# Optimization experiments

Measured on AMD Instinct MI355X. Metric: run time of the kernel, lower is better.

The kernel has to match this reference:

```python
"""Two-layer interleaved hybrid trunk for a chunk-causal streaming encoder.

Layer i uses token mixer (i mod 2):
  mixer 0: differential attention (Diff-Transformer) with rotary positions and a
           block-causal chunk mask (CHUNK = 64 frames),
  mixer 1: Conformer convolution module (pointwise+GLU -> causal depthwise conv
           width 31 -> LayerNorm over channels -> swish -> pointwise).
Every layer is followed by a dense SwiGLU FFN. Each sub-layer uses DeepNorm
post-normalisation: x <- LayerNorm(alpha * x + sublayer(x)).

Input  x: (BATCH, SEQ, D_MODEL) float32
Output  : (BATCH, SEQ, D_MODEL)
"""
import math
import jax, jax.numpy as jnp
from jax import lax

D_MODEL = 1024
BATCH = 4
SEQ = 8192
DEPTH = 2

CHUNK = 64
N_MIXERS = 2
N_ATTN_LAYERS = (DEPTH + 1) // 2
N_CONV_LAYERS = DEPTH // 2
N_HEADS = 8
HEAD_DIM = 64
V_DIM = 2 * HEAD_DIM
ROPE_THETA = 10000.0
Q_BLOCK = 128
CONV_WIDTH = 31
D_FF = -(-(8 * D_MODEL) // (3 * 256)) * 256
LN_EPS = 1e-5
DEEPNORM_ALPHA = (2.0 * DEPTH) ** 0.25
DEEPNORM_BETA = (8.0 * DEPTH) ** -0.25
MASK_VALUE = -1e30


def layer_norm(x, g, b):
    xf = x.astype(jnp.float32)
    mu = jnp.mean(xf, axis=-1, keepdims=True)
    var = jnp.mean(jnp.square(xf - mu), axis=-1, keepdims=True)
    y = (xf - mu) * lax.rsqrt(var + LN_EPS)
    return (y * g.astype(jnp.float32) + b.astype(jnp.float32)).astype(x.dtype)


def rms_norm(x, g):
    xf = x.astype(jnp.float32)
    y = xf * lax.rsqrt(jnp.mean(jnp.square(xf), axis=-1, keepdims=True) + LN_EPS)
    return (y * g.astype(jnp.float32)).astype(x.dtype)


def rope_tables(seq_len, dim):
    pos = jnp.arange(seq_len, dtype=jnp.float32)
    inv_freq = ROPE_THETA ** (-jnp.arange(0, dim, 2, dtype=jnp.float32) / dim)
    ang = pos[:, None] * inv_freq[None, :]
    return jnp.cos(ang), jnp.sin(ang)


def apply_rope(x, cos, sin):
    half = x.shape[-1] // 2
    x1, x2 = x[..., :half], x[..., half:]
    c = cos[None, :, None, None, :].astype(x.dtype)
    s = sin[None, :, None, None, :].astype(x.dtype)
    return jnp.concatenate([x1 * c - x2 * s, x2 * c + x1 * s], axis=-1)


def diff_attention(x, w_qkv, w_o, lq1, lk1, lq2, lk2, subln_g, lambda_init):
    B, S, D = x.shape
    n_blocks = S // Q_BLOCK
    qkv = x @ w_qkv
    q, k, v = jnp.split(qkv, 3, axis=-1)
    q = q.reshape(B, S, N_HEADS, 2, HEAD_DIM)
    k = k.reshape(B, S, N_HEADS, 2, HEAD_DIM)
    v = v.reshape(B, S, N_HEADS, V_DIM).transpose(0, 2, 1, 3)
    cos, sin = rope_tables(S, HEAD_DIM)
    q = apply_rope(q, cos, sin) * (HEAD_DIM ** -0.5)
    k = apply_rope(k, cos, sin)
    q = q.transpose(0, 2, 3, 1, 4)
    k = k.transpose(0, 2, 3, 1, 4)
    q_blocks = jnp.moveaxis(q.reshape(B, N_HEADS, 2, n_blocks, Q_BLOCK, HEAD_DIM), 3, 0)

    lam = (jnp.exp(jnp.sum(lq1.astype(jnp.float32) * lk1.astype(jnp.float32)))
           - jnp.exp(jnp.sum(lq2.astype(jnp.float32) * lk2.astype(jnp.float32)))
           + lambda_init)
    key_chunk = jnp.arange(S) // CHUNK

    def block_fn(args):
        qb, blk = args
        s = jnp.einsum('bhmqd,bhmkd->bhmqk', qb, k).astype(jnp.float32)
        q_chunk = (blk * Q_BLOCK + jnp.arange(Q_BLOCK)) // CHUNK
        mask = key_chunk[None, :] <= q_chunk[:, None]
        s = jnp.where(mask[None, None, None], s, MASK_VALUE)
        p = jax.nn.softmax(s, axis=-1)
        attn = p[:, :, 0] - lam * p[:, :, 1]
        return jnp.einsum('bhqk,bhkv->bhqv', attn.astype(v.dtype), v)

    out = lax.map(block_fn, (q_blocks, jnp.arange(n_blocks)))
    out = out.transpose(1, 0, 3, 2, 4).reshape(B, S, N_HEADS, V_DIM)
    out = rms_norm(out, subln_g) * (1.0 - lambda_init)
    return out.reshape(B, S, N_HEADS * V_DIM) @ w_o


def conformer_conv(x, w_pw1, b_pw1, w_dw, b_dw, ln_g, ln_b, w_pw2, b_pw2):
    D = x.shape[-1]
    h = x @ w_pw1 + b_pw1
    a, gate = jnp.split(h, 2, axis=-1)
    h = a * jax.nn.sigmoid(gate)
    h = jnp.pad(h, ((0, 0), (CONV_WIDTH - 1, 0), (0, 0)))
    h = lax.conv_general_dilated(
        h, w_dw[:, None, :].astype(h.dtype), window_strides=(1,), padding='VALID',
        dimension_numbers=('NWC', 'WIO', 'NWC'), feature_group_count=D) + b_dw
    h = layer_norm(h, ln_g, ln_b)
    h = jax.nn.silu(h)
    return h @ w_pw2 + b_pw2


def swiglu_ffn(x, w_gate, w_up, w_down):
    return (jax.nn.silu(x @ w_gate) * (x @ w_up)) @ w_down


def setup_inputs(seed: int = 0) -> dict:
    key = jax.random.key(seed)
    ks = jax.random.split(key, 24)
    D = D_MODEL
    nrm = lambda k, shape, scale: jax.random.normal(k, shape, jnp.float32) * scale
    return {
        "x": nrm(ks[0], (BATCH, SEQ, D), 1.0),
        "attn_w_qkv": nrm(ks[1], (N_ATTN_LAYERS, D, 3 * D), D ** -0.5),
        "attn_w_o": nrm(ks[2], (N_ATTN_LAYERS, N_HEADS * V_DIM, D), DEEPNORM_BETA * D ** -0.5),
        "attn_lambda_q1": nrm(ks[3], (N_ATTN_LAYERS, HEAD_DIM), 0.1),
        "attn_lambda_k1": nrm(ks[4], (N_ATTN_LAYERS, HEAD_DIM), 0.1),
        "attn_lambda_q2": nrm(ks[5], (N_ATTN_LAYERS, HEAD_DIM), 0.1),
        "attn_lambda_k2": nrm(ks[6], (N_ATTN_LAYERS, HEAD_DIM), 0.1),
        "attn_subln_g": 1.0 + nrm(ks[7], (N_ATTN_LAYERS, V_DIM), 0.02),
        "conv_w_pw1": nrm(ks[8], (N_CONV_LAYERS, D, 2 * D), D ** -0.5),
        "conv_b_pw1": nrm(ks[9], (N_CONV_LAYERS, 2 * D), 0.02),
        "conv_w_dw": nrm(ks[10], (N_CONV_LAYERS, CONV_WIDTH, D), CONV_WIDTH ** -0.5),
        "conv_b_dw": nrm(ks[11], (N_CONV_LAYERS, D), 0.02),
        "conv_ln_g": 1.0 + nrm(ks[12], (N_CONV_LAYERS, D), 0.02),
        "conv_ln_b": nrm(ks[13], (N_CONV_LAYERS, D), 0.02),
        "conv_w_pw2": nrm(ks[14], (N_CONV_LAYERS, D, D), DEEPNORM_BETA * D ** -0.5),
        "conv_b_pw2": nrm(ks[15], (N_CONV_LAYERS, D), 0.02),
        "ffn_w_gate": nrm(ks[16], (DEPTH, D, D_FF), D ** -0.5),
        "ffn_w_up": nrm(ks[17], (DEPTH, D, D_FF), D ** -0.5),
        "ffn_w_down": nrm(ks[18], (DEPTH, D_FF, D), DEEPNORM_BETA * D_FF ** -0.5),
        "ln_g": 1.0 + nrm(ks[19], (DEPTH, 2, D), 0.02),
        "ln_b": nrm(ks[20], (DEPTH, 2, D), 0.02),
    }


def reference(x, attn_w_qkv, attn_w_o, attn_lambda_q1, attn_lambda_k1, attn_lambda_q2,
              attn_lambda_k2, attn_subln_g, conv_w_pw1, conv_b_pw1, conv_w_dw, conv_b_dw,
              conv_ln_g, conv_ln_b, conv_w_pw2, conv_b_pw2, ffn_w_gate, ffn_w_up,
              ffn_w_down, ln_g, ln_b):
    for i in range(DEPTH):
        j = i // N_MIXERS
        if i % N_MIXERS == 0:
            lambda_init = 0.8 - 0.6 * math.exp(-0.3 * i)
            y = diff_attention(x, attn_w_qkv[j], attn_w_o[j], attn_lambda_q1[j],
                               attn_lambda_k1[j], attn_lambda_q2[j], attn_lambda_k2[j],
                               attn_subln_g[j], lambda_init)
        else:
            y = conformer_conv(x, conv_w_pw1[j], conv_b_pw1[j], conv_w_dw[j], conv_b_dw[j],
                               conv_ln_g[j], conv_ln_b[j], conv_w_pw2[j], conv_b_pw2[j])
        x = layer_norm(DEEPNORM_ALPHA * x + y, ln_g[i, 0], ln_b[i, 0])
        f = swiglu_ffn(x, ffn_w_gate[i], ffn_w_up[i], ffn_w_down[i])
        x = layer_norm(DEEPNORM_ALPHA * x + f, ln_g[i, 1], ln_b[i, 1])
    return x
```

## Files before the change

### kernel.hip

```cpp
#include <hip/hip_runtime.h>
#include <hip/hip_cooperative_groups.h>
#include <cstdio>
#include <cstdint>
namespace cg = cooperative_groups;
namespace pg8 {
#define PG8_LAS __attribute__((address_space(3)))
typedef unsigned short bf16_t;
typedef short bf16x8 __attribute__((ext_vector_type(8)));
typedef float f32x4 __attribute__((ext_vector_type(4)));
typedef unsigned u32x4 __attribute__((ext_vector_type(4)));
constexpr int BM = 256, BK = 64, HALF = 128, HTB = HALF * BK * 2  , STAGE_BYTES = 8 * HTB, NXCD = 8, WGM = 8;

__host__ __device__ __forceinline__ int lds_byte(int r, int c) { const int st = (r >> 4) * 2 + (c >> 5), rr = r & 15, cc = c & 31, ob = rr * 64 + cc * 2; return st * 1024 + (ob ^ (((ob >> 9) & 1) << 5)); }
__host__ __device__ __forceinline__ void stage_rc(int b, int& R, int& C) { const int st = b / 1024, sb = b % 1024, swz = sb ^ (((sb >> 9) & 1) << 5); R = (st >> 1) * 16 + swz / 64; C = (st & 1) * 32 + (swz % 64) / 2; }
__host__ __device__ __forceinline__ int perm32(int rho) { const int n = rho >> 4, i = rho & 15; return 8 * (i >> 2) + 4 * n + (i & 3); }

struct Unit { int pm, pn; };
struct Gemm { const bf16_t* A; const bf16_t* Bt; int M, N, K; };

struct StaticOrder {
    int nM, nN, nwg, G, c;
    __host__ __device__ void init(int M, int N, int G_, int c_) { nM = M / BM; nN = N / BM; nwg = nM * nN; G = G_; c = c_; }
    __host__ __device__ bool next(int i, Unit& u) const {
        const long L = (long)i * G + c; if (L >= nwg) return false;
// ... 238 lines not shown
                for (int m = 0; m < 4; ++m)
#pragma unroll
                    for (int n = 0; n < 2; ++n) acc[a][b][m][n] = (f32x4){0.f, 0.f, 0.f, 0.f};
        cur = nxt; cA = nA; cB = nB; ++ui;
        if constexpr (ALIGN_EPI) { if (wr == 1) PG8_BAR; }
    }
    PG8_WAIT_V(0);
    if constexpr (!ALIGN_EPI) { if (wr == 0) PG8_BAR; }
    PG8_BAR;
    if constexpr (Epi::AFTER_DRAIN) { E.fused(acc, cur, wr, wc, fr, fq, lds, wid, lane); S.done(cur); }
#undef PG8_SA
#undef PG8_SB
#undef PG8_STAGE
#undef PG8_LDA
#undef PG8_LDB
#undef PG8_MMA
#undef PG8_WAIT_V
#undef PG8_WAIT_L
#undef PG8_BAR
#undef PG8_SCHED
}
}

namespace att {
#define ALAS __attribute__((address_space(3)))
typedef unsigned short bf16_t;
typedef short bf16x8 __attribute__((ext_vector_type(8)));
typedef short s16x4 __attribute__((ext_vector_type(4)));
typedef short v4i16_t __attribute__((ext_vector_type(4)));
typedef float f32x16 __attribute__((ext_vector_type(16)));
typedef float f32x4 __attribute__((ext_vector_type(4)));
typedef unsigned u32x4 __attribute__((ext_vector_type(4)));
constexpr int SEQ = 8192, PITCH = 1024;
constexpr int KBYTES = 8192, VBYTES = 16384, BUFB = KBYTES + VBYTES, WSF_OFF = 2 * BUFB, STG_OFF = WSF_OFF + 8 * 64 * 4, LDS_BYTES = STG_OFF + 8 * 8192;
__device__ __forceinline__ int crow(int r, int hi) { return (r & 3) + 8 * (r >> 2) + 4 * hi; }
__device__ __forceinline__ unsigned f2bf(float f) { unsigned u = __builtin_bit_cast(unsigned, f); return (u + 0x7fffu + ((u >> 16) & 1u)) >> 16; }
__device__ __forceinline__ s16x4 vtr(const ALAS unsigned char* p) { return __builtin_bit_cast(s16x4, __builtin_amdgcn_ds_read_tr16_b64_v4i16((ALAS v4i16_t*)p)); }
__device__ __forceinline__ float swapsum(float v) { auto rr = __builtin_amdgcn_permlane32_swap(__float_as_uint(v), __float_as_uint(v), false, false); return __uint_as_float(rr[0]) + __uint_as_float(rr[1]); }
__device__ __forceinline__ float swapmax(float v) { auto rr = __builtin_amdgcn_permlane32_swap(__float_as_uint(v), __float_as_uint(v), false, false); return fmaxf(__uint_as_float(rr[0]), __uint_as_float(rr[1])); }
#define ATT_GLDS(g, l) __builtin_amdgcn_global_load_lds((const unsigned*)(g), (ALAS unsigned*)(l), 16, 0, 0)
#define ATT_LWAIT() asm volatile("s_waitcnt lgkmcnt(0)" ::: "memory")

__device__ __forceinline__ void attn_unit(int b, int h, int qb, const bf16_t* Q, const bf16_t* K, const bf16_t* V, bf16_t* O, float* scr, ALAS unsigned char* shm, float lam, float outscale, const float* subg) {
    int tid_l = threadIdx.x; asm volatile("" : "+v"(tid_l));
    const int tid = tid_l, lane = tid & 63, r32 = lane & 31, hi = lane >> 5; const int wid = __builtin_amdgcn_readfirstlane(tid >> 6);
    const size_t rowbase = (size_t)b * SEQ; const int q0 = qb * 256;
    const int NT = 4 * qb + 4, cw = 4 * qb + (wid >> 1);
    const unsigned shm0 = (unsigned)(uintptr_t)shm;
    ALAS float* wsf = (ALAS float*)(shm + WSF_OFF) + wid * 64;
    float* myscr = scr + ((((rowbase + q0) >> 5) + wid) * 8 + h) * 4096;
    f32x16 o[4];
    for (int m = 0; m < 2; ++m) {
        const bf16_t* Qw = Q + (rowbase + q0 + wid * 32) * PITCH + h * 128 + m * 64;
        const bf16_t* ksrc = K + rowbase * PITCH + h * 128 + m * 64 + wid * 8;
        const bf16_t* vsrc = V + (rowbase + 16 * (wid & 3)) * PITCH + h * 128 + (wid >> 2) * 32;
        const unsigned koff = (unsigned)lane * (PITCH * 2), voff = (unsigned)(lane >> 2) * (PITCH * 2) + (unsigned)(lane & 3) * 16u;
        bf16x8 qr[4];
#pragma unroll
        for (int d0 = 0; d0 < 4; ++d0) qr[d0] = *(const bf16x8*)(Qw + (size_t)r32 * PITCH + d0 * 16 + hi * 8);
        float mhat = -1e30f, l = 0.f;
#pragma unroll
        for (int d0 = 0; d0 < 4; ++d0)
#pragma unroll
            for (int r = 0; r < 16; ++r) o[d0][r] = 0.f;
#define ATT_DMA(t, bufoff) do { const size_t go_ = (size_t)(t) * 64 * PITCH; pg8::glds_s(ksrc + go_, koff, shm0 + (unsigned)(bufoff) + (unsigned)wid * 1024u); \
            pg8::glds_s(vsrc + go_, voff, shm0 + (unsigned)(bufoff) + KBYTES + (unsigned)wid * 1024u); pg8::glds_s(vsrc + go_ + 64, voff, shm0 + (unsigned)(bufoff) + KBYTES + (unsigned)(wid + 8) * 1024u); } while (0)
        ATT_DMA(0, 0);
        for (int j = 0; j < NT; ++j) {
            asm volatile("s_waitcnt vmcnt(0)" ::: "memory");
            __syncthreads();
            const int bo = (j & 1) * BUFB;
            if (j + 1 < NT) ATT_DMA(j + 1, BUFB - bo);
            if (j <= cw) {
                const ALAS unsigned char* kb = shm + bo + hi * 1024 + r32 * 16;
                f32x16 p0, p1;
#pragma unroll
                for (int r = 0; r < 16; ++r) { p0[r] = 0.f; p1[r] = 0.f; }
#pragma unroll
                for (int d0 = 0; d0 < 4; ++d0) {
                    const bf16x8 b0 = *(const ALAS bf16x8*)(kb + d0 * 2048), b1 = *(const ALAS bf16x8*)(kb + d0 * 2048 + 512);
                    p0 = __builtin_amdgcn_mfma_f32_32x32x16_bf16(b0, qr[d0], p0, 0, 0, 0);
                    p1 = __builtin_amdgcn_mfma_f32_32x32x16_bf16(b1, qr[d0], p1, 0, 0, 0);
                }
                float rm = fmaxf(p0[0], p1[0]);
#pragma unroll
                for (int r = 1; r < 16; ++r) rm = fmaxf(rm, fmaxf(p0[r], p1[r]));
                rm = swapmax(rm);
                if (__any(rm > mhat + 8.0f)) {
                    const float mnew = fmaxf(mhat, rm), f = __builtin_amdgcn_exp2f(mhat - mnew); mhat = mnew; l *= f;
                    ATT_LWAIT();
                    if (hi == 0) wsf[r32] = f;
                    ATT_LWAIT();
#pragma unroll
                    for (int r = 0; r < 16; ++r) { const float fr_ = wsf[crow(r, hi)];
#pragma unroll
                        for (int d0 = 0; d0 < 4; ++d0) o[d0][r] *= fr_; }
                    ATT_LWAIT();
                }
                float sacc = 0.f;
#pragma unroll
                for (int r = 0; r < 16; ++r) { p0[r] = __builtin_amdgcn_exp2f(p0[r] - mhat); p1[r] = __builtin_amdgcn_exp2f(p1[r] - mhat); sacc += p0[r] + p1[r]; }
                l += sacc;
                bf16x8 pw[4];
#pragma unroll
                for (int ks = 0; ks < 4; ++ks) { u32x4 w;
#pragma unroll
                    for (int i = 0; i < 4; ++i) { const int r = 8 * (ks & 1) + 2 * i; const float a = (ks < 2) ? p0[r] : p1[r], c = (ks < 2) ? p0[r + 1] : p1[r + 1]; w[i] = pg8::cvt_pk_bf16(a, c); }
                    pw[ks] = __builtin_bit_cast(bf16x8, w); }
                const ALAS unsigned char* vp = shm + bo + KBYTES + ((lane >> 4) & 1) * 32 + (lane & 3) * 8 + (4 * hi + ((lane & 15) >> 2)) * 64;
#pragma unroll
                for (int d0 = 0; d0 < 4; ++d0)
#pragma unroll
                    for (int ks = 0; ks < 4; ++ks) {
                        const s16x4 lo = vtr(vp + d0 * 4096 + ks * 1024), hh = vtr(vp + d0 * 4096 + ks * 1024 + 512);
                        const bf16x8 vf = (bf16x8){lo[0], lo[1], lo[2], lo[3], hh[0], hh[1], hh[2], hh[3]};
                        o[d0] = __builtin_amdgcn_mfma_f32_32x32x16_bf16(pw[ks], vf, o[d0], 0, 0, 0);
                    }
            }
        }
#undef ATT_DMA
        const float lt = swapsum(l);
        ATT_LWAIT();
        if (hi == 0) wsf[32 + r32] = 1.0f / lt;
        ATT_LWAIT();
        float rli[16];
#pragma unroll
        for (int r = 0; r < 16; ++r) rli[r] = wsf[32 + crow(r, hi)];
        ATT_LWAIT();
        float* sp = myscr + lane * 4; asm volatile("" : "+v"(sp));
        if (m == 0) {
#pragma unroll
            for (int d0 = 0; d0 < 4; ++d0) {
#pragma unroll
                for (int r4 = 0; r4 < 4; ++r4) { f32x4 v;
#pragma unroll
                    for (int i = 0; i < 4; ++i) v[i] = o[d0][4 * r4 + i] * rli[4 * r4 + i];
                    *(f32x4*)(sp + (d0 * 4 + r4) * 256) = v; }
                asm volatile("" ::: "memory"); }
        } else {
            float ss[16];
#pragma unroll
            for (int r = 0; r < 16; ++r) ss[r] = 0.f;
#pragma unroll
            for (int d0 = 0; d0 < 4; ++d0) {
#pragma unroll
                for (int r4 = 0; r4 < 4; ++r4) { const f32x4 v0 = *(const f32x4*)(sp + (d0 * 4 + r4) * 256);
#pragma unroll
                    for (int i = 0; i < 4; ++i) { const int r = 4 * r4 + i; const float v = v0[i] - lam * (o[d0][r] * rli[r]); o[d0][r] = v; ss[r] += v * v; } }
                asm volatile("" ::: "memory"); }
#pragma unroll
            for (int r = 0; r < 16; ++r) {
#pragma unroll
                for (int k = 1; k < 32; k <<= 1) ss[r] += __shfl_xor(ss[r], k);
                ss[r] = __builtin_amdgcn_rsqf(ss[r] * (1.0f / 128.0f) + 1e-5f) * outscale;
            }
            ALAS unsigned char* stw = shm + STG_OFF + wid * 8192;
            ALAS unsigned short* stg = (ALAS unsigned short*)stw + (4 * hi) * 128 + r32;
#pragma unroll
            for (int d0 = 0; d0 < 4; ++d0) { const float gg = subg[32 * d0 + r32];
#pragma unroll
                for (int r = 0; r < 16; ++r) stg[((r & 3) + 8 * (r >> 2)) * 128 + 32 * d0] = (unsigned short)f2bf(o[d0][r] * ss[r] * gg); }
            ATT_LWAIT();
            bf16_t* Ow = O + (rowbase + q0 + wid * 32 + (lane >> 4)) * PITCH + h * 128 + (lane & 15) * 8; asm volatile("" : "+v"(Ow));
#pragma unroll
            for (int i = 0; i < 8; ++i) { const u32x4 v = *(const ALAS u32x4*)(stw + i * 1024 + lane * 16); *(u32x4*)(Ow + (size_t)i * 4 * PITCH) = v; }
            ATT_LWAIT();
        }
    }
}
}

#ifndef PHMASK
#define PHMASK 0xFFFF
#endif
constexpr int NWAVES = 8;
constexpr int M = 32768, D = 1024, FF = 2816, SEQ = 8192;
constexpr float LN_EPS = 1e-5f;
constexpr float ALPHA = 1.4142135623730951f;
constexpr size_t MiB = 1u << 20;
constexpr size_t WS_BAR = 0;
constexpr size_t WS_ST = 1 * MiB;
constexpr size_t WS_TAB = 2 * MiB;
constexpr size_t WS_WQKV = 4 * MiB, WS_WO = 10 * MiB, WS_PW1 = 12 * MiB, WS_PW2 = 16 * MiB, WS_GU0 = 18 * MiB, WS_GU1 = 29 * MiB, WS_DN0 = 40 * MiB, WS_DN1 = 46 * MiB;
constexpr size_t WS_XN = 64 * MiB;
constexpr size_t WS_Q = 128 * MiB, WS_K = 192 * MiB, WS_V = 256 * MiB;
constexpr size_t WS_H = 128 * MiB;
constexpr size_t WS_G = 128 * MiB, WS_C = 192 * MiB;
constexpr size_t WS_Z = 320 * MiB;
constexpr size_t WS_END = 448 * MiB;
constexpr int LDS_BYTES = 147456;

#define LAS __attribute__((address_space(3)))
typedef unsigned short bf16;
typedef unsigned v4u __attribute__((ext_vector_type(4)));
typedef unsigned v2u __attribute__((ext_vector_type(2)));
typedef float f32x4 __attribute__((ext_vector_type(4)));
#define LDS_WAIT() asm volatile("s_waitcnt lgkmcnt(0)" ::: "memory")
__device__ __forceinline__ unsigned f2bf(float f) { unsigned u = __builtin_bit_cast(unsigned, f); return (u + 0x7fffu + ((u >> 16) & 1u)) >> 16; }
__device__ __forceinline__ unsigned pk2(float lo, float hi) { return f2bf(lo) | (f2bf(hi) << 16); }
__device__ __forceinline__ float wave_sum(float v) {
#pragma unroll
    for (int o = 1; o < 64; o <<= 1) v += __shfl_xor(v, o);
    return v;
}
__device__ __forceinline__ int map_row(int mode, int n) {
    if (mode == 1) {
        if (n >= 2048) return n;
        const int region = n >> 10, within = n & 1023, slice = within >> 6, d = within & 63;
        return 256 * (region * 4 + (slice >> 2)) + 128 * (d >> 5) + 32 * (slice & 3) + (d & 31);
    }
    if (mode == 2) { const int half = n >> 10, j = n & 1023; return 256 * (j >> 7) + 128 * half + (j & 127); }
    if (mode == 3) return 256 * (n >> 7) + (n & 127);
    if (mode == 4) return 256 * (n >> 7) + 128 + (n & 127);
    return n;
}
__device__ __forceinline__ void transpose_item(const float* W, int K, int N, bf16* WT, int mode, LAS float* scr, int item, int lane) {
// ... 86 lines not shown
    for (int j = 0; j < 4; ++j) { gv[j] = *((const f32x4*)g + lane + 64 * j); bv[j] = *((const f32x4*)b + lane + 64 * j); }
    for (int row = gw; row < M; row += NGW) {
        const f32x4* zr = (const f32x4*)(Z + (size_t)row * D) + lane;
        f32x4 v[4]; float s = 0.f;
#pragma unroll
        for (int j = 0; j < 4; ++j) { v[j] = zr[64 * j]; s += (v[j].x + v[j].y) + (v[j].z + v[j].w); }
        const float mean = wave_sum(s) * (1.f / D); float s2 = 0.f;
#pragma unroll
        for (int j = 0; j < 4; ++j) { v[j] = v[j] - mean; s2 += (v[j].x * v[j].x + v[j].y * v[j].y) + (v[j].z * v[j].z + v[j].w * v[j].w); }
        const float rstd = 1.f / sqrtf(wave_sum(s2) * (1.f / D) + LN_EPS);
        if (OUT) {
            f32x4* orow = (f32x4*)(OUT + (size_t)row * D) + lane;
#pragma unroll
            for (int j = 0; j < 4; ++j) orow[64 * j] = v[j] * rstd * gv[j] + bv[j];
        } else {
            if (lane == 0) { ST[2 * row] = mean; ST[2 * row + 1] = rstd; }
            v2u* o8 = (v2u*)(XN + (size_t)row * D) + lane;
#pragma unroll
            for (int j = 0; j < 4; ++j) { const f32x4 y = v[j] * rstd * gv[j] + bv[j]; v2u w; w.x = pk2(y.x, y.y); w.y = pk2(y.z, y.w); o8[64 * j] = w; }
        }
    }
}

__global__ void __launch_bounds__(NWAVES * 64, 2) fwd_kernel(Args args) {
    extern __shared__ __attribute__((aligned(16))) unsigned char lds[];
    cg::grid_group grid = cg::this_grid();
    LAS unsigned char* L = (LAS unsigned char*)lds;
    const int tid = threadIdx.x, lane = tid & 63, wave = __builtin_amdgcn_readfirstlane(tid >> 6);
    const int G = gridDim.x, bx = blockIdx.x;
    const int vcu = (G % 8 == 0) ? (bx % 8) * (G / 8) + bx / 8 : bx;
    const int gw = vcu * NWAVES + wave, NGW = G * NWAVES;
    unsigned char* ws = args.ws;
    const float* x = args.in[0];
    const float *w_qkv = args.in[1], *w_o = args.in[2], *lq1 = args.in[3], *lk1 = args.in[4], *lq2 = args.in[5], *lk2 = args.in[6], *subln_g = args.in[7];
    const float *w_pw1 = args.in[8], *b_pw1 = args.in[9], *w_dw = args.in[10], *b_dw = args.in[11], *cln_g = args.in[12], *cln_b = args.in[13], *w_pw2 = args.in[14], *b_pw2 = args.in[15];
    const float *w_gate = args.in[16], *w_up = args.in[17], *w_down = args.in[18], *ln_g = args.in[19], *ln_b = args.in[20];
    float* ST = (float*)(ws + WS_ST); float* TAB = (float*)(ws + WS_TAB);
    bf16 *Wqkv_t = (bf16*)(ws + WS_WQKV), *Wo_t = (bf16*)(ws + WS_WO), *Wpw1_t = (bf16*)(ws + WS_PW1), *Wpw2_t = (bf16*)(ws + WS_PW2);
    bf16 *Wgu0 = (bf16*)(ws + WS_GU0), *Wgu1 = (bf16*)(ws + WS_GU1), *Wdn0 = (bf16*)(ws + WS_DN0), *Wdn1 = (bf16*)(ws + WS_DN1);
    bf16 *XN = (bf16*)(ws + WS_XN), *QB = (bf16*)(ws + WS_Q), *KB = (bf16*)(ws + WS_K), *VB = (bf16*)(ws + WS_V), *HB = (bf16*)(ws + WS_H), *GB = (bf16*)(ws + WS_G), *CB = (bf16*)(ws + WS_C);
    float* Z = (float*)(ws + WS_Z);

    volatile LAS unsigned* xbst = (volatile LAS unsigned*)(L + LDS_BYTES - 64);
    if (tid < 2) xbst[tid] = 0u;
    if (bx == 0) for (int u = tid; u < XCD_BAR_WORDS; u += NWAVES * 64) __hip_atomic_store((unsigned*)(ws + WS_BAR) + u, 0u, __ATOMIC_RELAXED, __HIP_MEMORY_SCOPE_AGENT);
    __syncthreads();
    {
        LAS float* scr = (LAS float*)(L + wave * 16384);
        constexpr int I_QKV = 16 * 96, I_O = 16 * 32, I_PW1 = 16 * 64, I_PW2 = 16 * 32, I_GU = 16 * 88, I_DN = 44 * 32;
        constexpr int NITEMS = I_QKV + I_O + I_PW1 + I_PW2 + 4 * I_GU + 2 * I_DN;
        for (int it = gw; it < NITEMS; it += NGW) {
            int r = it;
            if (r < I_QKV) { transpose_item(w_qkv, D, 3 * D, Wqkv_t, 1, scr, r, lane); continue; } r -= I_QKV;
            if (r < I_O) { transpose_item(w_o, D, D, Wo_t, 0, scr, r, lane); continue; } r -= I_O;
            if (r < I_PW1) { transpose_item(w_pw1, D, 2 * D, Wpw1_t, 2, scr, r, lane); continue; } r -= I_PW1;
            if (r < I_PW2) { transpose_item(w_pw2, D, D, Wpw2_t, 0, scr, r, lane); continue; } r -= I_PW2;
            if (r < I_GU) { transpose_item(w_gate, D, FF, Wgu0, 3, scr, r, lane); continue; } r -= I_GU;
            if (r < I_GU) { transpose_item(w_up, D, FF, Wgu0, 4, scr, r, lane); continue; } r -= I_GU;
            if (r < I_GU) { transpose_item(w_gate + (size_t)D * FF, D, FF, Wgu1, 3, scr, r, lane); continue; } r -= I_GU;
            if (r < I_GU) { transpose_item(w_up + (size_t)D * FF, D, FF, Wgu1, 4, scr, r, lane); continue; } r -= I_GU;
            if (r < I_DN) { transpose_item(w_down, FF, D, Wdn0, 0, scr, r, lane); continue; } r -= I_DN;
            transpose_item(w_down + (size_t)FF * D, FF, D, Wdn1, 0, scr, r, lane);
        }
        for (int row = gw; row < M; row += NGW) {
            const f32x4* xr = (const f32x4*)(x + (size_t)row * D) + lane; v2u* o8 = (v2u*)(XN + (size_t)row * D) + lane;
#pragma unroll
            for (int j = 0; j < 4; ++j) { const f32x4 y = xr[64 * j]; v2u w; w.x = pk2(y.x, y.y); w.y = pk2(y.z, y.w); o8[64 * j] = w; }
        }
        for (int e = bx * (NWAVES * 64) + tid; e < SEQ * 32; e += G * NWAVES * 64) {
            const int pos = e >> 5, i = e & 31, i8 = i & 7, i3 = i >> 3;
            double c = (i8 == 0) ? 1.0 : (i8 == 1) ? 0.7498942093324559 : (i8 == 2) ? 0.5623413251903491 : (i8 == 3) ? 0.4216965034285822 : (i8 == 4) ? 0.31622776601683794 : (i8 == 5) ? 0.23713737056616552 : (i8 == 6) ? 0.1778279410038923 : 0.1333521432163324;
            c *= (i3 == 0) ? 1.0 : (i3 == 1) ? 0.1 : (i3 == 2) ? 0.01 : 0.001;
            const double rev = (double)pos * c * 0.15915494309189535;
            const float fr = (float)(rev - __builtin_floor(rev));
            TAB[pos * 64 + i] = __builtin_amdgcn_cosf(fr); TAB[pos * 64 + 32 + i] = __builtin_amdgcn_sinf(fr);
        }
    }
    grid.sync();
    const XcdBarrier xbar = xcd_barrier_post((unsigned*)(ws + WS_BAR), xbst);

    if (PHMASK & (1 << 1)) {
        pg8::Gemm g{XN, Wqkv_t, M, 3 * D, D}; pg8::StaticOrder S; S.init(M, 3 * D, G, bx);
        pg8::EpiQKV E{QB, KB, VB, TAB, 0.125f * 1.4426950408889634f};
        pg8::gemm_phase<pg8::EpiQKV, pg8::StaticOrder, true, true>(L, g, S, E);
    }
    xcd_barrier(xbar);

    if (PHMASK & (1 << 2)) {
        const float d1 = wave_sum(lq1[lane] * lk1[lane]), d2 = wave_sum(lq2[lane] * lk2[lane]);
        const float lam = __expf(d1) - __expf(d2) + 0.2f;
        for (int idx = vcu; idx < 1024; idx += G) {
            const int v = idx & 255, i = idx >> 8, bh = v >> 3, s = v & 7;
            const int qb = (i == 0) ? 31 - s : (i == 1) ? 16 + s : (i == 2) ? 15 - s : s;
            att::attn_unit(bh >> 3, bh & 7, qb, QB, KB, VB, XN, Z, L, lam, 0.8f, subln_g);
        }
    }
    xcd_barrier(xbar);

    if (PHMASK & (1 << 3)) {
        pg8::Gemm g{XN, Wo_t, M, D, D}; pg8::StaticOrder S; S.init(M, D, G, bx);
        pg8::EpiResid<0> E{x, Z, nullptr, nullptr, nullptr, nullptr, ALPHA};
        pg8::gemm_phase<pg8::EpiResid<0>, pg8::StaticOrder, true, true>(L, g, S, E);
    }
    xcd_barrier(xbar);
    ln_phase(Z, XN, ST, ln_g, ln_b, nullptr, gw, NGW, lane);
    xcd_barrier(xbar);

    for (int layer = 0; layer < 2; ++layer) {
        if (layer == 1) {
            if (PHMASK & (1 << 8)) {
                pg8::Gemm g{XN, Wpw1_t, M, 2 * D, D}; pg8::StaticOrder S; S.init(M, 2 * D, G, bx);
                pg8::EpiGLU E{GB, b_pw1};
                pg8::gemm_phase<pg8::EpiGLU, pg8::StaticOrder, true, true>(L, g, S, E);
            }
            xcd_barrier(xbar);
            if (PHMASK & (1 << 9)) {
                int ctid = threadIdx.x; asm volatile("" : "+v"(ctid));
                const int clane = ctid & 63, cwave = __builtin_amdgcn_readfirstlane(ctid >> 6);
                LAS unsigned* tile = (LAS unsigned*)L;
                LAS float* red = (LAS float*)(L + 126976);
                LAS float* stat = red + 512;
                float w0[31], w1[31];
#pragma unroll
                for (int t = 0; t < 31; ++t) { w0[t] = w_dw[t * D + 2 * ctid]; w1[t] = w_dw[t * D + 2 * ctid + 1]; }
                const float bd0 = b_dw[2 * ctid], bd1 = b_dw[2 * ctid + 1], g0 = cln_g[2 * ctid], g1 = cln_g[2 * ctid + 1], bb0 = cln_b[2 * ctid], bb1 = cln_b[2 * ctid + 1];
                for (int unit = vcu; unit < M / 32; unit += G) {
                    const int row0 = unit * 32, s0 = row0 & (SEQ - 1);
                    __syncthreads();
                    for (int p = ctid; p < 62 * 128; p += NWAVES * 64) { const int rr = p >> 7, ch = p & 127;
                        v4u v = (v4u){0u, 0u, 0u, 0u}; if (s0 - 30 + rr >= 0) v = *(const v4u*)(GB + (size_t)(row0 - 30 + rr) * D + ch * 8);
                        *(LAS v4u*)(L + rr * 2048 + ch * 16) = v; }
                    __syncthreads();
#pragma unroll 1
                    for (int r = 0; r < 32; ++r) {
                        float y0 = bd0, y1 = bd1; const LAS unsigned* tp = tile + r * 512 + ctid;
#pragma unroll
                        for (int t = 0; t < 31; ++t) { const unsigned u = tp[t * 512]; y0 += w0[t] * __uint_as_float(u << 16); y1 += w1[t] * __uint_as_float(u & 0xffff0000u); }
                        const float s = wave_sum(y0 + y1), q = wave_sum(y0 * y0 + y1 * y1);
                        if (clane == 0) { red[(cwave * 32 + r) * 2] = s; red[(cwave * 32 + r) * 2 + 1] = q; }
                    }
                    __syncthreads();
                    if (ctid < 32) { float s = 0.f, q = 0.f;
#pragma unroll
                        for (int w = 0; w < 8; ++w) { s += red[(w * 32 + ctid) * 2]; q += red[(w * 32 + ctid) * 2 + 1]; }
                        const float mean = s * (1.f / D), var = q * (1.f / D) - mean * mean;
                        stat[2 * ctid] = mean; stat[2 * ctid + 1] = 1.f / sqrtf(fmaxf(var, 0.f) + LN_EPS); }
                    __syncthreads();
#pragma unroll 1
                    for (int r = 0; r < 32; ++r) {
                        float y0 = bd0, y1 = bd1; const LAS unsigned* tp = tile + r * 512 + ctid;
#pragma unroll
                        for (int t = 0; t < 31; ++t) { const unsigned u = tp[t * 512]; y0 += w0[t] * __uint_as_float(u << 16); y1 += w1[t] * __uint_as_float(u & 0xffff0000u); }
                        const float mean = stat[2 * r], rstd = stat[2 * r + 1];
                        float n0 = (y0 - mean) * rstd * g0 + bb0, n1 = (y1 - mean) * rstd * g1 + bb1;
                        n0 = n0 * __builtin_amdgcn_rcpf(1.0f + __builtin_amdgcn_exp2f(n0 * -1.4426950408889634f));
                        n1 = n1 * __builtin_amdgcn_rcpf(1.0f + __builtin_amdgcn_exp2f(n1 * -1.4426950408889634f));
                        *(unsigned*)(CB + (size_t)(row0 + r) * D + 2 * ctid) = pk2(n0, n1);
                    }
                }
                __syncthreads();
            }
            xcd_barrier(xbar);
            if (PHMASK & (1 << 10)) {
                pg8::Gemm g{CB, Wpw2_t, M, D, D}; pg8::StaticOrder S; S.init(M, D, G, bx);
                pg8::EpiResid<1> E{Z, Z, ST, ln_g + 1 * D, ln_b + 1 * D, b_pw2, ALPHA};
                pg8::gemm_phase<pg8::EpiResid<1>, pg8::StaticOrder, true, true>(L, g, S, E);
            }
            xcd_barrier(xbar);
            ln_phase(Z, XN, ST, ln_g + 2 * D, ln_b + 2 * D, nullptr, gw, NGW, lane);
            xcd_barrier(xbar);
        }
        if (PHMASK & (1 << 5)) {
            pg8::Gemm g{XN, layer ? Wgu1 : Wgu0, M, 2 * FF, D}; pg8::StaticOrder S; S.init(M, 2 * FF, G, bx);
            pg8::EpiSwiGLU E{HB, FF};
            pg8::gemm_phase<pg8::EpiSwiGLU, pg8::StaticOrder, true, true>(L, g, S, E);
        }
        xcd_barrier(xbar);
        if (PHMASK & (1 << 6)) {
            pg8::Gemm g{HB, layer ? Wdn1 : Wdn0, M, D, FF}; pg8::StaticOrder S; S.init(M, D, G, bx);
            pg8::EpiResid<1> E{Z, Z, ST, ln_g + (2 * layer) * D, ln_b + (2 * layer) * D, nullptr, ALPHA};
            pg8::gemm_phase<pg8::EpiResid<1>, pg8::StaticOrder, true, true>(L, g, S, E);
        }
        xcd_barrier(xbar);
        if (layer == 0) { ln_phase(Z, XN, ST, ln_g + 1 * D, ln_b + 1 * D, nullptr, gw, NGW, lane); xcd_barrier(xbar); }
        else ln_phase(Z, nullptr, ST, ln_g + 3 * D, ln_b + 3 * D, args.out, gw, NGW, lane);
    }
}

extern "C" void kernel_launch(void* const* d_in, const int* in_sizes, int n_in, void* d_out, int out_size, void* d_ws, size_t ws_size, hipStream_t stream) {
    static int grid = 0;
// ... 21 lines not shown
```

Measured before the change: 3.321 ms.

## Software-pipeline diff-attention QK/PV, restructure depthwise conv, pack small params

Attention now uses a three-stage K ring and V triple buffer, so each wave runs the QK MFMAs for tile j while the softmax finish and PV MFMAs for tile j-1 proceed. The running max is folded into the QK accumulator init, and max reductions use max3. The depthwise conv loads its tile via global_load_lds, keeps all 32 output rows in registers so the conv is computed once instead of twice, and reduces LayerNorm stats with a butterfly shuffle. Small parameter vectors are copied into a packed workspace region. The trade-off is much higher register pressure, which could hurt occupancy or cause spills.

```diff
diff --git a/kernel.hip b/kernel.hip
--- a/kernel.hip
+++ b/kernel.hip
@@ -294,12 +294,17 @@
 typedef float f32x4 __attribute__((ext_vector_type(4)));
 typedef unsigned u32x4 __attribute__((ext_vector_type(4)));
 constexpr int SEQ = 8192, PITCH = 1024;
-constexpr int KBYTES = 8192, VBYTES = 16384, BUFB = KBYTES + VBYTES, WSF_OFF = 2 * BUFB, STG_OFF = WSF_OFF + 8 * 64 * 4, LDS_BYTES = STG_OFF + 8 * 8192;
+constexpr int KBYTES = 8192, VBYTES = 16384, VOFF0 = 3 * KBYTES, WSF_OFF = VOFF0 + 3 * VBYTES, STG_OFF = WSF_OFF + 8 * 64 * 4, LDS_BYTES = STG_OFF + 8 * 8192;
+#ifndef ATT_GRP_SHIFT
+#define ATT_GRP_SHIFT 2
+#endif
 __device__ __forceinline__ int crow(int r, int hi) { return (r & 3) + 8 * (r >> 2) + 4 * hi; }
 __device__ __forceinline__ unsigned f2bf(float f) { unsigned u = __builtin_bit_cast(unsigned, f); return (u + 0x7fffu + ((u >> 16) & 1u)) >> 16; }
 __device__ __forceinline__ s16x4 vtr(const ALAS unsigned char* p) { return __builtin_bit_cast(s16x4, __builtin_amdgcn_ds_read_tr16_b64_v4i16((ALAS v4i16_t*)p)); }
 __device__ __forceinline__ float swapsum(float v) { auto rr = __builtin_amdgcn_permlane32_swap(__float_as_uint(v), __float_as_uint(v), false, false); return __uint_as_float(rr[0]) + __uint_as_float(rr[1]); }
 __device__ __forceinline__ float swapmax(float v) { auto rr = __builtin_amdgcn_permlane32_swap(__float_as_uint(v), __float_as_uint(v), false, false); return fmaxf(__uint_as_float(rr[0]), __uint_as_float(rr[1])); }
+__device__ __forceinline__ float max3f(float a, float b, float c) { float r; asm("v_max3_f32 %0, %1, %2, %3" : "=v"(r) : "v"(a), "v"(b), "v"(c)); return r; }
+__device__ __forceinline__ float max2f(float a, float b) { float r; asm("v_max_f32_e32 %0, %1, %2" : "=v"(r) : "v"(a), "v"(b)); return r; }
 #define ATT_GLDS(g, l) __builtin_amdgcn_global_load_lds((const unsigned*)(g), (ALAS unsigned*)(l), 16, 0, 0)
 #define ATT_LWAIT() asm volatile("s_waitcnt lgkmcnt(0)" ::: "memory")
 
@@ -318,68 +323,92 @@
         const bf16_t* vsrc = V + (rowbase + 16 * (wid & 3)) * PITCH + h * 128 + (wid >> 2) * 32;
         const unsigned koff = (unsigned)lane * (PITCH * 2), voff = (unsigned)(lane >> 2) * (PITCH * 2) + (unsigned)(lane & 3) * 16u;
         bf16x8 qr[4];
-#pragma unroll
-        for (int d0 = 0; d0 < 4; ++d0) qr[d0] = *(const bf16x8*)(Qw + (size_t)r32 * PITCH + d0 * 16 + hi * 8);
-        float mhat = -1e30f, l = 0.f;
+        unsigned qoff = (unsigned)r32 * (PITCH * 2) + (unsigned)hi * 16u; asm volatile("" : "+v"(qoff));
+#pragma unroll
+        for (int d0 = 0; d0 < 4; ++d0) qr[d0] = *(const bf16x8*)((const char*)Qw + (qoff + (unsigned)d0 * 32u));
+        float mhat = 0.f, l = 0.f; f32x16 negm;
+#pragma unroll
+        for (int r = 0; r < 16; ++r) negm[r] = 0.f;
 #pragma unroll
         for (int d0 = 0; d0 < 4; ++d0)
 #pragma unroll
             for (int r = 0; r < 16; ++r) o[d0][r] = 0.f;
-#define ATT_DMA(t, bufoff) do { const size_t go_ = (size_t)(t) * 64 * PITCH; pg8::glds_s(ksrc + go_, koff, shm0 + (unsigned)(bufoff) + (unsigned)wid * 1024u); \
-            pg8::glds_s(vsrc + go_, voff, shm0 + (unsigned)(bufoff) + KBYTES + (unsigned)wid * 1024u); pg8::glds_s(vsrc + go_ + 64, voff, shm0 + (unsigned)(bufoff) + KBYTES + (unsigned)(wid + 8) * 1024u); } while (0)
-        ATT_DMA(0, 0);
-        for (int j = 0; j < NT; ++j) {
+        bf16x8 pw[4];
+#pragma unroll
+        for (int ks = 0; ks < 4; ++ks) pw[ks] = (bf16x8){0, 0, 0, 0, 0, 0, 0, 0};
+#define ATT_DMA(t, koffs, voffs) do { const size_t go_ = (size_t)(t) * 64 * PITCH; pg8::glds_s(ksrc + go_, koff, shm0 + (unsigned)(koffs) + (unsigned)wid * 1024u); \
+            pg8::glds_s(vsrc + go_, voff, shm0 + (unsigned)(voffs) + (unsigned)wid * 1024u); pg8::glds_s(vsrc + go_ + 64, voff, shm0 + (unsigned)(voffs) + (unsigned)(wid + 8) * 1024u); } while (0)
+#define ATT_QK(P0, P1, koffs) do { \
+            const ALAS unsigned char* kb = shm + (koffs) + hi * 1024 + r32 * 16; \
+            bf16x8 kf[8]; \
+            _Pragma("unroll") for (int d0 = 0; d0 < 4; ++d0) { kf[2 * d0] = *(const ALAS bf16x8*)(kb + d0 * 2048); kf[2 * d0 + 1] = *(const ALAS bf16x8*)(kb + d0 * 2048 + 512); } \
+            P0 = __builtin_amdgcn_mfma_f32_32x32x16_bf16(kf[0], qr[0], negm, 0, 0, 0); P1 = __builtin_amdgcn_mfma_f32_32x32x16_bf16(kf[1], qr[0], negm, 0, 0, 0); \
+            _Pragma("unroll") for (int d0 = 1; d0 < 4; ++d0) { P0 = __builtin_amdgcn_mfma_f32_32x32x16_bf16(kf[2 * d0], qr[d0], P0, 0, 0, 0); P1 = __builtin_amdgcn_mfma_f32_32x32x16_bf16(kf[2 * d0 + 1], qr[d0], P1, 0, 0, 0); } \
+        } while (0)
+#define ATT_FIN(P0, P1) do { \
+            float sacc = 0.f; \
+            _Pragma("unroll") for (int r = 0; r < 16; ++r) { P1[r] = __builtin_amdgcn_exp2f(P1[r]); sacc += P0[r] + P1[r]; } \
+            l += sacc; \
+            _Pragma("unroll") for (int ks = 0; ks < 4; ++ks) { u32x4 w; \
+                _Pragma("unroll") for (int i = 0; i < 4; ++i) { const int r = 8 * (ks & 1) + 2 * i; const float a = (ks < 2) ? P0[r] : P1[r], c = (ks < 2) ? P0[r + 1] : P1[r + 1]; w[i] = pg8::cvt_pk_bf16(a, c); } \
+                pw[ks] = __builtin_bit_cast(bf16x8, w); } \
+        } while (0)
+#define ATT_PART(P0, P1, j_) do { \
+            float rma = max3f(P0[0], P0[1], P1[0]), rmb = max3f(P0[2], P0[3], P1[1]); rma = max3f(rma, P1[2], P1[3]); \
+            _Pragma("unroll") for (int r = 4; r < 16; r += 4) { rma = max3f(rma, P0[r], P0[r + 1]); rmb = max3f(rmb, P0[r + 2], P0[r + 3]); rma = max3f(rma, P1[r], P1[r + 1]); rmb = max3f(rmb, P1[r + 2], P1[r + 3]); } \
+            float rm = swapmax(max2f(rma, rmb)); \
+            const bool first_ = ((j_) == 0); \
+            if (first_ || __any(rm > 8.0f)) { \
+                const float dl = first_ ? rm : fmaxf(rm, 0.f), f = first_ ? 1.0f : __builtin_amdgcn_exp2f(-dl); mhat += dl; l *= f; \
+                _Pragma("unroll") for (int r = 0; r < 16; ++r) { P0[r] -= dl; P1[r] -= dl; negm[r] = -mhat; } \
+                ATT_LWAIT(); \
+                if (hi == 0) wsf[r32] = f; \
+                ATT_LWAIT(); \
+                _Pragma("unroll") for (int r = 0; r < 16; ++r) { const float fr_ = wsf[crow(r, hi)]; \
+                    _Pragma("unroll") for (int d0 = 0; d0 < 4; ++d0) o[d0][r] *= fr_; } \
+                ATT_LWAIT(); \
+            } \
+            _Pragma("unroll") for (int r = 0; r < 16; ++r) P0[r] = __builtin_amdgcn_exp2f(P0[r]); \
+        } while (0)
+#define ATT_PV(voffs) do { \
+            const ALAS unsigned char* vp = shm + (voffs) + ((lane >> 4) & 1) * 32 + (lane & 3) * 8 + (4 * hi + ((lane & 15) >> 2)) * 64; \
+            _Pragma("unroll") for (int ks = 0; ks < 4; ++ks) \
+                _Pragma("unroll") for (int d0 = 0; d0 < 4; ++d0) { \
+                    const s16x4 lo = vtr(vp + d0 * 4096 + ks * 1024), hh = vtr(vp + d0 * 4096 + ks * 1024 + 512); \
+                    const bf16x8 vf = (bf16x8){lo[0], lo[1], lo[2], lo[3], hh[0], hh[1], hh[2], hh[3]}; \
+                    o[d0] = __builtin_amdgcn_mfma_f32_32x32x16_bf16(pw[ks], vf, o[d0], 0, 0, 0); } \
+        } while (0)
+#define ATT_STEP(PC0, PC1, PP0, PP1, j_) do { const int jj = (j_); \
+            if (jj + 1 < NT) asm volatile("s_waitcnt vmcnt(3)" ::: "memory"); else if (jj + 1 == NT) asm volatile("s_waitcnt vmcnt(2)" ::: "memory"); else asm volatile("s_waitcnt vmcnt(0)" ::: "memory"); \
+            __syncthreads(); \
+            if (jj + 2 < NT) { const size_t go_ = (size_t)(jj + 2) * 64 * PITCH; pg8::glds_s(ksrc + go_, koff, shm0 + (unsigned)(s2 * KBYTES) + (unsigned)wid * 1024u); } \
+            if (jj + 1 < NT) { const size_t go_ = (size_t)(jj + 1) * 64 * PITCH; const unsigned vd_ = shm0 + (unsigned)(VOFF0 + s1 * VBYTES); \
+                pg8::glds_s(vsrc + go_, voff, vd_ + (unsigned)wid * 1024u); pg8::glds_s(vsrc + go_ + 64, voff, vd_ + (unsigned)(wid + 8) * 1024u); } \
+            if (jj <= cw) ATT_QK(PC0, PC1, s0 * KBYTES); \
+            if (jj >= 1 && jj - 1 <= cw) { ATT_FIN(PP0, PP1); ATT_PV(VOFF0 + s2 * VBYTES); } \
+            if (jj <= cw) ATT_PART(PC0, PC1, jj); \
+            { const int t_ = s0; s0 = s1; s1 = s2; s2 = t_; } \
+        } while (0)
+        {
             asm volatile("s_waitcnt vmcnt(0)" ::: "memory");
-            __syncthreads();
-            const int bo = (j & 1) * BUFB;
-            if (j + 1 < NT) ATT_DMA(j + 1, BUFB - bo);
-            if (j <= cw) {
-                const ALAS unsigned char* kb = shm + bo + hi * 1024 + r32 * 16;
-                f32x16 p0, p1;
-#pragma unroll
-                for (int r = 0; r < 16; ++r) { p0[r] = 0.f; p1[r] = 0.f; }
-#pragma unroll
-                for (int d0 = 0; d0 < 4; ++d0) {
-                    const bf16x8 b0 = *(const ALAS bf16x8*)(kb + d0 * 2048), b1 = *(const ALAS bf16x8*)(kb + d0 * 2048 + 512);
-                    p0 = __builtin_amdgcn_mfma_f32_32x32x16_bf16(b0, qr[d0], p0, 0, 0, 0);
-                    p1 = __builtin_amdgcn_mfma_f32_32x32x16_bf16(b1, qr[d0], p1, 0, 0, 0);
-                }
-                float rm = fmaxf(p0[0], p1[0]);
-#pragma unroll
-                for (int r = 1; r < 16; ++r) rm = fmaxf(rm, fmaxf(p0[r], p1[r]));
-                rm = swapmax(rm);
-                if (__any(rm > mhat + 8.0f)) {
-                    const float mnew = fmaxf(mhat, rm), f = __builtin_amdgcn_exp2f(mhat - mnew); mhat = mnew; l *= f;
-                    ATT_LWAIT();
-                    if (hi == 0) wsf[r32] = f;
-                    ATT_LWAIT();
-#pragma unroll
-                    for (int r = 0; r < 16; ++r) { const float fr_ = wsf[crow(r, hi)];
-#pragma unroll
-                        for (int d0 = 0; d0 < 4; ++d0) o[d0][r] *= fr_; }
-                    ATT_LWAIT();
-                }
-                float sacc = 0.f;
-#pragma unroll
-                for (int r = 0; r < 16; ++r) { p0[r] = __builtin_amdgcn_exp2f(p0[r] - mhat); p1[r] = __builtin_amdgcn_exp2f(p1[r] - mhat); sacc += p0[r] + p1[r]; }
-                l += sacc;
-                bf16x8 pw[4];
-#pragma unroll
-                for (int ks = 0; ks < 4; ++ks) { u32x4 w;
-#pragma unroll
-                    for (int i = 0; i < 4; ++i) { const int r = 8 * (ks & 1) + 2 * i; const float a = (ks < 2) ? p0[r] : p1[r], c = (ks < 2) ? p0[r + 1] : p1[r + 1]; w[i] = pg8::cvt_pk_bf16(a, c); }
-                    pw[ks] = __builtin_bit_cast(bf16x8, w); }
-                const ALAS unsigned char* vp = shm + bo + KBYTES + ((lane >> 4) & 1) * 32 + (lane & 3) * 8 + (4 * hi + ((lane & 15) >> 2)) * 64;
-#pragma unroll
-                for (int d0 = 0; d0 < 4; ++d0)
-#pragma unroll
-                    for (int ks = 0; ks < 4; ++ks) {
-                        const s16x4 lo = vtr(vp + d0 * 4096 + ks * 1024), hh = vtr(vp + d0 * 4096 + ks * 1024 + 512);
-                        const bf16x8 vf = (bf16x8){lo[0], lo[1], lo[2], lo[3], hh[0], hh[1], hh[2], hh[3]};
-                        o[d0] = __builtin_amdgcn_mfma_f32_32x32x16_bf16(pw[ks], vf, o[d0], 0, 0, 0);
-                    }
-            }
-        }
+            pg8::glds_s(ksrc, koff, shm0 + (unsigned)wid * 1024u);
+            pg8::glds_s(ksrc + (size_t)64 * PITCH, koff, shm0 + (unsigned)KBYTES + (unsigned)wid * 1024u);
+            pg8::glds_s(vsrc, voff, shm0 + (unsigned)VOFF0 + (unsigned)wid * 1024u); pg8::glds_s(vsrc + 64, voff, shm0 + (unsigned)VOFF0 + (unsigned)(wid + 8) * 1024u);
+        }
+        int s0 = 0, s1 = 1, s2 = 2;
+        f32x16 pA0, pA1, pB0, pB1;
+#pragma unroll
+        for (int r = 0; r < 16; ++r) { pA0[r] = 0.f; pA1[r] = 0.f; pB0[r] = 0.f; pB1[r] = 0.f; }
+        for (int j = 0; j <= NT; j += 2) {
+            ATT_STEP(pA0, pA1, pB0, pB1, j);
+            if (j + 1 <= NT) ATT_STEP(pB0, pB1, pA0, pA1, j + 1);
+        }
+        __syncthreads();
+#undef ATT_QK
+#undef ATT_FIN
+#undef ATT_PART
+#undef ATT_PV
+#undef ATT_STEP
 #undef ATT_DMA
         const float lt = swapsum(l);
         ATT_LWAIT();
@@ -389,7 +418,8 @@
 #pragma unroll
         for (int r = 0; r < 16; ++r) rli[r] = wsf[32 + crow(r, hi)];
         ATT_LWAIT();
-        float* sp = myscr + lane * 4; asm volatile("" : "+v"(sp));
+        int lane2 = lane; asm volatile("" : "+v"(lane2));
+        float* sp = (float*)((char*)myscr + (unsigned)lane2 * 16u);
         if (m == 0) {
 #pragma unroll
             for (int d0 = 0; d0 < 4; ++d0) {
@@ -419,13 +449,13 @@
             ALAS unsigned char* stw = shm + STG_OFF + wid * 8192;
             ALAS unsigned short* stg = (ALAS unsigned short*)stw + (4 * hi) * 128 + r32;
 #pragma unroll
-            for (int d0 = 0; d0 < 4; ++d0) { const float gg = subg[32 * d0 + r32];
+            for (int d0 = 0; d0 < 4; ++d0) { const float gg = subg[32 * d0 + (lane2 & 31)];
 #pragma unroll
                 for (int r = 0; r < 16; ++r) stg[((r & 3) + 8 * (r >> 2)) * 128 + 32 * d0] = (unsigned short)f2bf(o[d0][r] * ss[r] * gg); }
             ATT_LWAIT();
-            bf16_t* Ow = O + (rowbase + q0 + wid * 32 + (lane >> 4)) * PITCH + h * 128 + (lane & 15) * 8; asm volatile("" : "+v"(Ow));
-#pragma unroll
-            for (int i = 0; i < 8; ++i) { const u32x4 v = *(const ALAS u32x4*)(stw + i * 1024 + lane * 16); *(u32x4*)(Ow + (size_t)i * 4 * PITCH) = v; }
+            bf16_t* Ow = (bf16_t*)((char*)(O + (rowbase + q0 + wid * 32) * PITCH + h * 128) + ((unsigned)(lane2 >> 4) * (PITCH * 2) + (unsigned)(lane2 & 15) * 16u));
+#pragma unroll
+            for (int i = 0; i < 8; ++i) { const u32x4 v = *(const ALAS u32x4*)(stw + i * 1024 + lane2 * 16); *(u32x4*)(Ow + (size_t)i * 4 * PITCH) = v; }
             ATT_LWAIT();
         }
     }
@@ -444,6 +474,8 @@
 constexpr size_t WS_ST = 1 * MiB;
 constexpr size_t WS_TAB = 2 * MiB;
 constexpr size_t WS_WQKV = 4 * MiB, WS_WO = 10 * MiB, WS_PW1 = 12 * MiB, WS_PW2 = 16 * MiB, WS_GU0 = 18 * MiB, WS_GU1 = 29 * MiB, WS_DN0 = 40 * MiB, WS_DN1 = 46 * MiB;
+constexpr size_t WS_PAR = 52 * MiB;
+constexpr int PO_LQ1 = 0, PO_LK1 = 64, PO_LQ2 = 128, PO_LK2 = 192, PO_SUBG = 256, PO_BPW1 = 384, PO_WDW = 2432, PO_BDW = 34176, PO_CLNG = 35200, PO_CLNB = 36224, PO_BPW2 = 37248, PO_LNG = 38272, PO_LNB = 42368, PO_END = 46464;
 constexpr size_t WS_XN = 64 * MiB;
 constexpr size_t WS_Q = 128 * MiB, WS_K = 192 * MiB, WS_V = 256 * MiB;
 constexpr size_t WS_H = 128 * MiB;
@@ -596,9 +628,10 @@
     const int gw = vcu * NWAVES + wave, NGW = G * NWAVES;
     unsigned char* ws = args.ws;
     const float* x = args.in[0];
-    const float *w_qkv = args.in[1], *w_o = args.in[2], *lq1 = args.in[3], *lk1 = args.in[4], *lq2 = args.in[5], *lk2 = args.in[6], *subln_g = args.in[7];
-    const float *w_pw1 = args.in[8], *b_pw1 = args.in[9], *w_dw = args.in[10], *b_dw = args.in[11], *cln_g = args.in[12], *cln_b = args.in[13], *w_pw2 = args.in[14], *b_pw2 = args.in[15];
-    const float *w_gate = args.in[16], *w_up = args.in[17], *w_down = args.in[18], *ln_g = args.in[19], *ln_b = args.in[20];
+    const float *w_qkv = args.in[1], *w_o = args.in[2], *w_pw1 = args.in[8], *w_pw2 = args.in[14], *w_gate = args.in[16], *w_up = args.in[17], *w_down = args.in[18];
+    float* PARW = (float*)(ws + WS_PAR); const float* PAR = PARW;
+    const float *lq1 = PAR + PO_LQ1, *lk1 = PAR + PO_LK1, *lq2 = PAR + PO_LQ2, *lk2 = PAR + PO_LK2, *subln_g = PAR + PO_SUBG, *b_pw1 = PAR + PO_BPW1, *w_dw = PAR + PO_WDW, *b_dw = PAR + PO_BDW;
+    const float *cln_g = PAR + PO_CLNG, *cln_b = PAR + PO_CLNB, *b_pw2 = PAR + PO_BPW2, *ln_g = PAR + PO_LNG, *ln_b = PAR + PO_LNB;
     float* ST = (float*)(ws + WS_ST); float* TAB = (float*)(ws + WS_TAB);
     bf16 *Wqkv_t = (bf16*)(ws + WS_WQKV), *Wo_t = (bf16*)(ws + WS_WO), *Wpw1_t = (bf16*)(ws + WS_PW1), *Wpw2_t = (bf16*)(ws + WS_PW2);
     bf16 *Wgu0 = (bf16*)(ws + WS_GU0), *Wgu1 = (bf16*)(ws + WS_GU1), *Wdn0 = (bf16*)(ws + WS_DN0), *Wdn1 = (bf16*)(ws + WS_DN1);
@@ -631,6 +664,14 @@
 #pragma unroll
             for (int j = 0; j < 4; ++j) { const f32x4 y = xr[64 * j]; v2u w; w.x = pk2(y.x, y.y); w.y = pk2(y.z, y.w); o8[64 * j] = w; }
         }
+        for (int e = bx * (NWAVES * 64) + tid; e < PO_END; e += G * NWAVES * 64) {
+            float v;
+            if (e < PO_LK1) v = args.in[3][e - PO_LQ1]; else if (e < PO_LQ2) v = args.in[4][e - PO_LK1]; else if (e < PO_LK2) v = args.in[5][e - PO_LQ2]; else if (e < PO_SUBG) v = args.in[6][e - PO_LK2];
+            else if (e < PO_BPW1) v = args.in[7][e - PO_SUBG]; else if (e < PO_WDW) v = args.in[9][e - PO_BPW1]; else if (e < PO_BDW) v = args.in[10][e - PO_WDW]; else if (e < PO_CLNG) v = args.in[11][e - PO_BDW];
+            else if (e < PO_CLNB) v = args.in[12][e - PO_CLNG]; else if (e < PO_BPW2) v = args.in[13][e - PO_CLNB]; else if (e < PO_LNG) v = args.in[15][e - PO_BPW2]; else if (e < PO_LNB) v = args.in[19][e - PO_LNG];
+            else v = args.in[20][e - PO_LNB];
+            PARW[e] = v;
+        }
         for (int e = bx * (NWAVES * 64) + tid; e < SEQ * 32; e += G * NWAVES * 64) {
             const int pos = e >> 5, i = e & 31, i8 = i & 7, i3 = i >> 3;
             double c = (i8 == 0) ? 1.0 : (i8 == 1) ? 0.7498942093324559 : (i8 == 2) ? 0.5623413251903491 : (i8 == 3) ? 0.4216965034285822 : (i8 == 4) ? 0.31622776601683794 : (i8 == 5) ? 0.23713737056616552 : (i8 == 6) ? 0.1778279410038923 : 0.1333521432163324;
@@ -684,42 +725,50 @@
                 LAS unsigned* tile = (LAS unsigned*)L;
                 LAS float* red = (LAS float*)(L + 126976);
                 LAS float* stat = red + 512;
-                float w0[31], w1[31];
-#pragma unroll
-                for (int t = 0; t < 31; ++t) { w0[t] = w_dw[t * D + 2 * ctid]; w1[t] = w_dw[t * D + 2 * ctid + 1]; }
-                const float bd0 = b_dw[2 * ctid], bd1 = b_dw[2 * ctid + 1], g0 = cln_g[2 * ctid], g1 = cln_g[2 * ctid + 1], bb0 = cln_b[2 * ctid], bb1 = cln_b[2 * ctid + 1];
+                const unsigned L0 = (unsigned)(uintptr_t)L;
                 for (int unit = vcu; unit < M / 32; unit += G) {
                     const int row0 = unit * 32, s0 = row0 & (SEQ - 1);
+                    int c2 = ctid; asm volatile("" : "+v"(c2));
+                    float w0[31], w1[31];
+#pragma unroll
+                    for (int t = 0; t < 31; ++t) { const float2 wv = *(const float2*)(w_dw + t * D + 2 * c2); w0[t] = wv.x; w1[t] = wv.y; }
+                    const float bd0 = b_dw[2 * c2], bd1 = b_dw[2 * c2 + 1];
+                    for (int p = cwave; p < 124; p += NWAVES) { const int rr = p >> 1;
+                        if (s0 == 0 && rr < 30) *(LAS v4u*)(L + p * 1024 + clane * 16) = (v4u){0u, 0u, 0u, 0u};
+                        else pg8::glds_s(GB + (size_t)(row0 - 30 + rr) * D + (p & 1) * 512, (unsigned)clane * 16u, L0 + (unsigned)p * 1024u); }
+                    asm volatile("s_waitcnt vmcnt(0)" ::: "memory");
                     __syncthreads();
-                    for (int p = ctid; p < 62 * 128; p += NWAVES * 64) { const int rr = p >> 7, ch = p & 127;
-                        v4u v = (v4u){0u, 0u, 0u, 0u}; if (s0 - 30 + rr >= 0) v = *(const v4u*)(GB + (size_t)(row0 - 30 + rr) * D + ch * 8);
-                        *(LAS v4u*)(L + rr * 2048 + ch * 16) = v; }
+                    float y0[32], y1[32];
+#pragma unroll
+                    for (int r = 0; r < 32; ++r) { y0[r] = bd0; y1[r] = bd1; }
+#pragma unroll
+                    for (int k = 0; k < 62; ++k) { const unsigned xk = tile[k * 512 + c2]; const float a0 = __uint_as_float(xk << 16), a1 = __uint_as_float(xk & 0xffff0000u);
+#pragma unroll
+                        for (int r = 0; r < 32; ++r) { const int t = k - r; if (t >= 0 && t <= 30) { y0[r] += w0[t] * a0; y1[r] += w1[t] * a1; } } }
+                    float vals[64];
+#pragma unroll
+                    for (int r = 0; r < 32; ++r) { vals[2 * r] = y0[r] + y1[r]; vals[2 * r + 1] = y0[r] * y0[r] + y1[r] * y1[r]; }
+#define CONV_BFLY(MK) do { const bool up = (clane & (MK)) != 0; _Pragma("unroll") for (int k = 0; k < (MK); ++k) { const float a = vals[k], b = vals[k + (MK)]; const float snd = up ? a : b, kp = up ? b : a; vals[k] = kp + __shfl_xor(snd, (MK)); } } while (0)
+                    CONV_BFLY(32); CONV_BFLY(16); CONV_BFLY(8); CONV_BFLY(4); CONV_BFLY(2); CONV_BFLY(1);
+#undef CONV_BFLY
+                    red[cwave * 64 + clane] = vals[0];
                     __syncthreads();
-#pragma unroll 1
-                    for (int r = 0; r < 32; ++r) {
-                        float y0 = bd0, y1 = bd1; const LAS unsigned* tp = tile + r * 512 + ctid;
-#pragma unroll
-                        for (int t = 0; t < 31; ++t) { const unsigned u = tp[t * 512]; y0 += w0[t] * __uint_as_float(u << 16); y1 += w1[t] * __uint_as_float(u & 0xffff0000u); }
-                        const float s = wave_sum(y0 + y1), q = wave_sum(y0 * y0 + y1 * y1);
-                        if (clane == 0) { red[(cwave * 32 + r) * 2] = s; red[(cwave * 32 + r) * 2 + 1] = q; }
-                    }
-                    __syncthreads();
-                    if (ctid < 32) { float s = 0.f, q = 0.f;
-#pragma unroll
-                        for (int w = 0; w < 8; ++w) { s += red[(w * 32 + ctid) * 2]; q += red[(w * 32 + ctid) * 2 + 1]; }
-                        const float mean = s * (1.f / D), var = q * (1.f / D) - mean * mean;
+                    if (ctid < 32) { float sm = 0.f, q = 0.f;
+#pragma unroll
+                        for (int w = 0; w < 8; ++w) { sm += red[w * 64 + 2 * ctid]; q += red[w * 64 + 2 * ctid + 1]; }
+                        const float mean = sm * (1.f / D), var = q * (1.f / D) - mean * mean;
                         stat[2 * ctid] = mean; stat[2 * ctid + 1] = 1.f / sqrtf(fmaxf(var, 0.f) + LN_EPS); }
                     __syncthreads();
-#pragma unroll 1
+                    int c3 = ctid; asm volatile("" : "+v"(c3));
+                    const float g0 = cln_g[2 * c3], g1 = cln_g[2 * c3 + 1], bb0 = cln_b[2 * c3], bb1 = cln_b[2 * c3 + 1];
+                    unsigned* op = (unsigned*)(CB + (size_t)row0 * D) + c3;
+#pragma unroll
                     for (int r = 0; r < 32; ++r) {
-                        float y0 = bd0, y1 = bd1; const LAS unsigned* tp = tile + r * 512 + ctid;
-#pragma unroll
-                        for (int t = 0; t < 31; ++t) { const unsigned u = tp[t * 512]; y0 += w0[t] * __uint_as_float(u << 16); y1 += w1[t] * __uint_as_float(u & 0xffff0000u); }
                         const float mean = stat[2 * r], rstd = stat[2 * r + 1];
-                        float n0 = (y0 - mean) * rstd * g0 + bb0, n1 = (y1 - mean) * rstd * g1 + bb1;
+                        float n0 = (y0[r] - mean) * rstd * g0 + bb0, n1 = (y1[r] - mean) * rstd * g1 + bb1;
                         n0 = n0 * __builtin_amdgcn_rcpf(1.0f + __builtin_amdgcn_exp2f(n0 * -1.4426950408889634f));
                         n1 = n1 * __builtin_amdgcn_rcpf(1.0f + __builtin_amdgcn_exp2f(n1 * -1.4426950408889634f));
-                        *(unsigned*)(CB + (size_t)(row0 + r) * D + 2 * ctid) = pk2(n0, n1);
+                        op[r * 512] = pk2(n0, n1);
                     }
                 }
                 __syncthreads();
```

Result: faster. 3.191 ms (-3.9%).
